# Kernel optimization log

Hardware: AMD Instinct MI355X
Metric: run time of the kernel (lower is better)

Reference implementation:

```python
"""Hybrid decoder layer with parallel head groups (Hymba-style), NoPE, pre-RMSNorm and Gemma-3n-style per-layer input embeddings.

One layer = one mixer sub-layer:
  h = RMSNorm(x)
  [A-group columns | B-group columns] = h @ W_in   (single combined input projection)
  A: gated DeltaNet (short causal conv on q/k/v, L2-normed q/k, per-head data-dependent decay, delta rule), chunked,
     per-head output RMSNorm, times SiLU(z_A)
  B: DSA-style sparse attention: lightning indexer I[t,s] = sum_h w[t,h] relu(q_idx[t,h].k_idx[s]), causal top-k key
     selection, gathered-key softmax attention with QK-norm (NoPE, GQA), times SiLU(z_B)
  x = x + concat([o_A, o_B]) @ W_out
  x = x + (p[i] @ W_ple) * sigmoid(RMSNorm(x) @ W_gate + b_gate)
Inputs: x (BATCH, SEQ, D_MODEL), p (DEPTH, BATCH, SEQ, 256), per-layer weights stacked on a leading DEPTH axis.
Output: (BATCH, SEQ, D_MODEL).
"""
import jax, jax.numpy as jnp
from jax import lax
import numpy as np

D_MODEL = 1024
BATCH = 4
SEQ = 4096
DEPTH = 1

PLE_DIM = 256
EPS = 1e-6
A_HEADS = 4
A_DK = 128
A_DV = 128
A_CONV = 4
A_CHUNK = 64
A_WIDTH = A_HEADS * A_DV
A_CONV_CH = 2 * A_HEADS * A_DK + A_WIDTH
B_HEADS = 8
B_KV_HEADS = 2
B_HD = 64
B_WIDTH = B_HEADS * B_HD
IDX_HEADS = 8
IDX_DIM = 128
TOPK_MAX = 256
Q_BLOCK = 128

MIX_WIDTH = A_WIDTH + B_WIDTH
IN_SIZES = (
    A_HEADS * A_DK,
    A_HEADS * A_DK,
    A_WIDTH,
    A_WIDTH,
    A_HEADS,
    A_HEADS,
    B_WIDTH,
    B_KV_HEADS * B_HD,
    B_KV_HEADS * B_HD,
    B_WIDTH,
    IDX_HEADS * IDX_DIM,
    IDX_DIM,
    IDX_HEADS,
)
IN_WIDTH = sum(IN_SIZES)
IN_OFFSETS = tuple(int(s) for s in np.cumsum(IN_SIZES)[:-1])


def rms_norm(x, gain):
    xf = x.astype(jnp.float32)
    y = xf * lax.rsqrt(jnp.mean(xf * xf, axis=-1, keepdims=True) + EPS)
    return (y * gain.astype(jnp.float32)).astype(x.dtype)


def l2_norm(x):
    return x * lax.rsqrt(jnp.sum(x * x, axis=-1, keepdims=True) + EPS)


def causal_dwconv(x, w):
    c = x.shape[-1]
    return lax.conv_general_dilated(
        x, w[:, None, :].astype(x.dtype), window_strides=(1,), padding=[(A_CONV - 1, 0)],
        dimension_numbers=('NWC', 'WIO', 'NWC'), feature_group_count=c)


def gated_delta_rule_chunked(q, k, v, g, beta):
    """S_t = exp(g_t)(I - b_t k_t k_t^T) S_{t-1} + b_t k_t v_t^T ; o_t = S_t^T q_t.
    q,k [B,L,H,DK], v [B,L,H,DV], g (log decay <= 0), beta [B,L,H]; float32. Returns [B,L,H,DV]."""
    bn, seq_len, nh, dk = q.shape
    dv = v.shape[-1]
    c = A_CHUNK
    nc = seq_len // c

    def chunks(t):
        t = jnp.moveaxis(t, 2, 1)
        return t.reshape(bn, nh, nc, c, *t.shape[3:])

    q, k, v, g, beta = chunks(q), chunks(k), chunks(v), chunks(g), chunks(beta)
    g_cum = jnp.cumsum(g, axis=-1)
    tril = jnp.tril(jnp.ones((c, c), dtype=bool))
    strict = jnp.tril(jnp.ones((c, c), dtype=bool), -1)
    diff = g_cum[..., :, None] - g_cum[..., None, :]
    decay = jnp.where(tril, jnp.exp(jnp.where(tril, diff, 0.0)), 0.0)
    k_beta = k * beta[..., None]
    v_beta = v * beta[..., None]
    eye = jnp.eye(c, dtype=jnp.float32)
    kkt = jnp.einsum('bhncd,bhnsd->bhncs', k_beta, k) * decay
    a_mat = eye + jnp.where(strict, kkt, 0.0)
    t_mat = lax.linalg.triangular_solve(a_mat, jnp.broadcast_to(eye, a_mat.shape),
                                        left_side=True, lower=True, unit_diagonal=True)
    value = jnp.einsum('bhncs,bhnse->bhnce', t_mat, v_beta)
    k_cumdecay = jnp.einsum('bhncs,bhnsd->bhncd', t_mat, k_beta * jnp.exp(g_cum)[..., None])
    attn_intra = jnp.einsum('bhncd,bhnsd->bhncs', q, k) * decay
    q_decay = q * jnp.exp(g_cum)[..., None]
    k_decay = k * jnp.exp(g_cum[..., -1:] - g_cum)[..., None]
    g_last = jnp.exp(g_cum[..., -1])

    def step(state, inp):
        qd, kd, val, kcd, att, gl = inp
        v_new = val - jnp.einsum('bhcd,bhde->bhce', kcd, state)
        o = jnp.einsum('bhcd,bhde->bhce', qd, state) + jnp.einsum('bhcs,bhse->bhce', att, v_new)
        state = state * gl[..., None, None] + jnp.einsum('bhcd,bhce->bhde', kd, v_new)
        return state, o

    xs = tuple(jnp.moveaxis(t, 2, 0) for t in (q_decay, k_decay, value, k_cumdecay, attn_intra, g_last))
    s0 = jnp.zeros((bn, nh, dk, dv), jnp.float32)
    _, o = lax.scan(step, s0, xs)
    return o.transpose(1, 0, 3, 2, 4).reshape(bn, seq_len, nh, dv)


def dsa_sparse_attention(q, k, v, iq, ik, iw):
    """q [B,L,HB,D] (normed), k/v [B,L,G,D], iq [B,L,HI,DI], ik [B,L,DI], iw [B,L,HI]. Returns [B,L,B_WIDTH]."""
    bn, seq_len = q.shape[:2]
    n_sel = min(TOPK_MAX, seq_len // 4)
    n_blocks = seq_len // Q_BLOCK
    rep = B_HEADS // B_KV_HEADS
    qg = q.reshape(bn, seq_len, B_KV_HEADS, rep, B_HD)
    key_pos = jnp.arange(seq_len)
    scale = B_HD ** -0.5
    gather = jax.vmap(lambda tb, ib: tb[ib])

    def block(i):
        start = i * Q_BLOCK
        q_b = lax.dynamic_slice_in_dim(qg, start, Q_BLOCK, axis=1)
        iq_b = lax.dynamic_slice_in_dim(iq, start, Q_BLOCK, axis=1)
        iw_b = lax.dynamic_slice_in_dim(iw, start, Q_BLOCK, axis=1)
        q_pos = start + jnp.arange(Q_BLOCK)
        logits = jnp.einsum('bqhd,bsd->bqhs', iq_b, ik)
        score = jnp.einsum('bqh,bqhs->bqs', iw_b.astype(jnp.float32),
                           jax.nn.relu(logits.astype(jnp.float32)))
        causal = key_pos[None, :] <= q_pos[:, None]
        score = jnp.where(causal[None], score, -jnp.inf)
        _, idx = lax.top_k(score, n_sel)
        k_sel = gather(k, idx)
        v_sel = gather(v, idx)
        s = jnp.einsum('bqgrd,bqkgd->bqgrk', q_b, k_sel).astype(jnp.float32) * scale
        valid = idx <= q_pos[None, :, None]
        s = jnp.where(valid[:, :, None, None, :], s, -jnp.inf)
        prob = jax.nn.softmax(s, axis=-1).astype(v.dtype)
        o = jnp.einsum('bqgrk,bqkgd->bqgrd', prob, v_sel)
        return o.reshape(bn, Q_BLOCK, B_WIDTH)

    out = lax.map(block, jnp.arange(n_blocks))
    return out.transpose(1, 0, 2, 3).reshape(bn, seq_len, B_WIDTH)


def setup_inputs(seed: int = 0) -> dict:
    key = jax.random.key(seed)
    ks = jax.random.split(key, 16)
    f32 = jnp.float32
    x = jax.random.normal(ks[0], (BATCH, SEQ, D_MODEL), f32)
    p = jax.random.normal(ks[1], (DEPTH, BATCH, SEQ, PLE_DIM), f32)
    attn_norm_w = 1.0 + 0.02 * jax.random.normal(ks[2], (DEPTH, D_MODEL), f32)
    w_in = jax.random.normal(ks[3], (DEPTH, D_MODEL, IN_WIDTH), f32) * D_MODEL ** -0.5
    conv_w = jax.random.normal(ks[4], (DEPTH, A_CONV, A_CONV_CH), f32) * A_CONV ** -0.5
    a_log = jnp.log(jax.random.uniform(ks[5], (DEPTH, A_HEADS), f32, minval=1.0, maxval=16.0))
    dt = jnp.exp(jax.random.uniform(ks[6], (DEPTH, A_HEADS), f32,
                                    minval=float(np.log(1e-3)), maxval=float(np.log(1e-1))))
    dt_bias = dt + jnp.log(-jnp.expm1(-dt))
    a_out_norm_w = 1.0 + 0.02 * jax.random.normal(ks[7], (DEPTH, A_DV), f32)
    b_q_norm_w = 1.0 + 0.02 * jax.random.normal(ks[8], (DEPTH, B_HD), f32)
    b_k_norm_w = 1.0 + 0.02 * jax.random.normal(ks[9], (DEPTH, B_HD), f32)
    w_out = jax.random.normal(ks[10], (DEPTH, MIX_WIDTH, D_MODEL), f32) * MIX_WIDTH ** -0.5
    w_ple = jax.random.normal(ks[11], (DEPTH, PLE_DIM, D_MODEL), f32) * PLE_DIM ** -0.5
    ple_gate_norm_w = 1.0 + 0.02 * jax.random.normal(ks[12], (DEPTH, D_MODEL), f32)
    w_ple_gate = jax.random.normal(ks[13], (DEPTH, D_MODEL, D_MODEL), f32) * D_MODEL ** -0.5
    b_ple_gate = 0.01 * jax.random.normal(ks[14], (DEPTH, D_MODEL), f32)
    return {"x": x, "p": p, "attn_norm_w": attn_norm_w, "w_in": w_in, "conv_w": conv_w,
            "a_log": a_log, "dt_bias": dt_bias, "a_out_norm_w": a_out_norm_w,
            "b_q_norm_w": b_q_norm_w, "b_k_norm_w": b_k_norm_w, "w_out": w_out,
            "w_ple": w_ple, "ple_gate_norm_w": ple_gate_norm_w, "w_ple_gate": w_ple_gate,
            "b_ple_gate": b_ple_gate}


def reference(x, p, attn_norm_w, w_in, conv_w, a_log, dt_bias, a_out_norm_w, b_q_norm_w,
              b_k_norm_w, w_out, w_ple, ple_gate_norm_w, w_ple_gate, b_ple_gate):
    bn, seq_len, _ = x.shape
    f32 = jnp.float32
    for i in range(DEPTH):
        h = rms_norm(x, attn_norm_w[i])
        proj = h @ w_in[i]
        (a_q, a_k, a_v, a_z, a_b, a_a, b_q, b_k, b_v, b_z,
         i_q, i_k, i_w) = jnp.split(proj, IN_OFFSETS, axis=-1)

        qkv = jax.nn.silu(causal_dwconv(jnp.concatenate([a_q, a_k, a_v], axis=-1), conv_w[i]))
        aq, ak, av = jnp.split(qkv, (A_HEADS * A_DK, 2 * A_HEADS * A_DK), axis=-1)
        aq = l2_norm(aq.astype(f32).reshape(bn, seq_len, A_HEADS, A_DK)) * (A_DK ** -0.5)
        ak = l2_norm(ak.astype(f32).reshape(bn, seq_len, A_HEADS, A_DK))
        av = av.astype(f32).reshape(bn, seq_len, A_HEADS, A_DV)
        beta = jax.nn.sigmoid(a_b.astype(f32))
        g = -jnp.exp(a_log[i].astype(f32)) * jax.nn.softplus(a_a.astype(f32) + dt_bias[i].astype(f32))
        o_a = gated_delta_rule_chunked(aq, ak, av, g, beta)
        o_a = rms_norm(o_a, a_out_norm_w[i]).reshape(bn, seq_len, A_WIDTH).astype(x.dtype)
        o_a = o_a * jax.nn.silu(a_z)

        bq = rms_norm(b_q.reshape(bn, seq_len, B_HEADS, B_HD), b_q_norm_w[i])
        bk = rms_norm(b_k.reshape(bn, seq_len, B_KV_HEADS, B_HD), b_k_norm_w[i])
        bv = b_v.reshape(bn, seq_len, B_KV_HEADS, B_HD)
        iq = i_q.reshape(bn, seq_len, IDX_HEADS, IDX_DIM)
        iw = i_w * (IDX_HEADS ** -0.5 * IDX_DIM ** -0.5)
        o_b = dsa_sparse_attention(bq, bk, bv, iq, i_k, iw) * jax.nn.silu(b_z)

        x = x + jnp.concatenate([o_a, o_b], axis=-1) @ w_out[i]

        gate = jax.nn.sigmoid(rms_norm(x, ple_gate_norm_w[i]) @ w_ple_gate[i] + b_ple_gate[i])
        x = x + (p[i] @ w_ple[i]) * gate
    return x
```

## Files before the change

### kernel.hip

```cpp
#include <hip/hip_runtime.h>
#include <hip/hip_cooperative_groups.h>
#include <cstdio>
namespace cg = cooperative_groups;

typedef unsigned short u16;
typedef unsigned int u32;
typedef unsigned long long u64;
using bf16x8 = __attribute__((ext_vector_type(8))) short;
using f32x16 = __attribute__((ext_vector_type(16))) float;
using f32x4 = __attribute__((ext_vector_type(4))) float;
using u32x4 = __attribute__((ext_vector_type(4))) unsigned;
#define DI __device__ __forceinline__
#define MFMA32(a, b, c) __builtin_amdgcn_mfma_f32_32x32x16_bf16((a), (b), (c), 0, 0, 0)
#define MFMA16(a, b, c) __builtin_amdgcn_mfma_f32_16x16x32_bf16((a), (b), (c), 0, 0, 0)

constexpr int T_ = 16384;
constexpr float EPS = 1e-6f;

constexpr size_t OFF_WT_IN = 0;
constexpr size_t OFF_WT_OUT = OFF_WT_IN + (size_t)4608 * 1024 * 2;
constexpr size_t OFF_WT_GATE = OFF_WT_OUT + (size_t)1024 * 1024 * 2;
constexpr size_t OFF_WT_PLE = OFF_WT_GATE + (size_t)1024 * 1024 * 2;
constexpr size_t OFF_PB = OFF_WT_PLE + (size_t)1024 * 256 * 2;
constexpr size_t OFF_SUMSQ = OFF_PB + (size_t)T_ * 256 * 2;
constexpr size_t OFF_QKV = OFF_SUMSQ + (size_t)T_ * 4;
constexpr size_t OFF_MIXA = OFF_QKV;
constexpr size_t OFF_AZ = OFF_QKV + (size_t)T_ * 1536 * 2;
constexpr size_t OFF_BQ = OFF_AZ + (size_t)T_ * 512 * 2;
constexpr size_t OFF_BKV = OFF_BQ + (size_t)T_ * 512 * 2;
constexpr size_t OFF_BZ = OFF_BKV + (size_t)T_ * 256 * 2;
constexpr size_t OFF_IQ = OFF_BZ + (size_t)T_ * 512 * 2;
constexpr size_t OFF_IK = OFF_IQ + (size_t)T_ * 1024 * 2;
constexpr size_t OFF_SMALL = OFF_IK + (size_t)T_ * 128 * 2;
constexpr size_t OFF_H = OFF_SMALL + (size_t)T_ * 16 * 4;
constexpr size_t OFF_WNEG = OFF_H;
constexpr size_t OFF_KDT = OFF_WNEG + (size_t)1024 * 8192 * 2;
constexpr size_t OFF_UT = OFF_H + (size_t)T_ * 1024 * 2;
constexpr size_t OFF_QD = OFF_UT + (size_t)1024 * 8192 * 2;
constexpr size_t OFF_ATT = OFF_QD + (size_t)1024 * 8192 * 2;
constexpr size_t OFF_GL = OFF_ATT + (size_t)1024 * 4096 * 2;
constexpr size_t OFF_BAR = OFF_GL + 4096;
constexpr size_t OFF_MIXB = OFF_BAR + 16384;
constexpr size_t WS_END = OFF_MIXB + (size_t)T_ * 512 * 2;
constexpr size_t OFF_X1 = OFF_AZ;
constexpr size_t OFF_X1B = OFF_X1 + (size_t)T_ * 1024 * 4;
static_assert(OFF_X1B + (size_t)T_ * 1024 * 2 <= OFF_UT, "x1 alias overlaps live data");
static_assert(WS_END <= (size_t)256 * 1024 * 1024, "ws too small");
constexpr size_t OOFF_HST = 0;
constexpr size_t OOFF_VNT = OOFF_HST + (size_t)1024 * 16384 * 2;
constexpr size_t OOFF_IDX = OOFF_VNT + (size_t)1024 * 8192 * 2;
static_assert(OOFF_IDX + (size_t)T_ * 256 * 2 <= (size_t)T_ * 1024 * 4, "d_out scratch");

constexpr int LDS_BYTES = 72 * 1024;

struct Params {
  const float *x, *p, *attn_norm_w, *w_in, *conv_w, *a_log, *dt_bias, *a_out_norm_w, *b_q_norm_w, *b_k_norm_w,
      *w_out, *w_ple, *ple_gate_norm_w, *w_ple_gate, *b_ple_gate;
  float* out;
  char* ws;
};

DI int otid() { int t = threadIdx.x; asm volatile("" : "+v"(t)); return t; }
DI float dpp_xor1(float v) { return __int_as_float(__builtin_amdgcn_update_dpp(0, __float_as_int(v), 0xB1, 0xF, 0xF, true)); }
DI float dpp_xor2(float v) { return __int_as_float(__builtin_amdgcn_update_dpp(0, __float_as_int(v), 0x4E, 0xF, 0xF, true)); }
DI float dpp_xor8(float v) { return __int_as_float(__builtin_amdgcn_update_dpp(0, __float_as_int(v), 0x128, 0xF, 0xF, true)); }
using u32x2 = __attribute__((ext_vector_type(2))) unsigned;
DI void nt_st1(void* p, u32 a) { __builtin_nontemporal_store(a, (u32*)p); }
DI void nt_st2(void* p, u32 a, u32 b) { u32x2 v = {a, b}; __builtin_nontemporal_store(v, (u32x2*)p); }
DI void nt_st4(void* p, uint4 o) { u32x4 v = {o.x, o.y, o.z, o.w}; __builtin_nontemporal_store(v, (u32x4*)p); }
DI u32x4 nt_ld4(const void* p) { return __builtin_nontemporal_load((const u32x4*)p); }
DI u16 f2bf(float x) { u32 u = __float_as_uint(x); u += 0x7fffu + ((u >> 16) & 1u); return (u16)(u >> 16); }
DI float bf2f(u16 v) { return __uint_as_float(((u32)v) << 16); }
DI u32 pack2(float a, float b) { return (u32)f2bf(a) | ((u32)f2bf(b) << 16); }
DI float bflo(u32 v) { return __uint_as_float(v << 16); }
DI float bfhi(u32 v) { return __uint_as_float(v & 0xffff0000u); }
DI float sigmoidf_(float x) { return 1.f / (1.f + __expf(-x)); }
DI float siluf_(float x) { return x / (1.f + __expf(-x)); }
DI f32x16 zero16() { f32x16 z; for (int i = 0; i < 16; ++i) z[i] = 0.f; return z; }
DI f32x4 zero4() { f32x4 z; for (int i = 0; i < 4; ++i) z[i] = 0.f; return z; }


#define XB_TMO      128
#define XB_XCNT(j)  (256  + 64 * (j))
#define XB_XSUB(j)  (1280 + 64 * (j))
#define XB_XGEN(j)  (2304 + 64 * (j))
#define XB_TOP      3328
#define XB_TOPGEN   3392
#define XCD_BAR_WORDS 3456
#define XB_SPIN_CAP (1u << 22)
#define LAS __attribute__((address_space(3)))
DI unsigned xb_ld(unsigned* p) { return __hip_atomic_load(p, __ATOMIC_RELAXED, __HIP_MEMORY_SCOPE_AGENT); }
DI unsigned xb_add(unsigned* p, unsigned v) { return __hip_atomic_fetch_add(p, v, __ATOMIC_RELAXED, __HIP_MEMORY_SCOPE_AGENT); }
DI unsigned xb_xcc_id() { return (unsigned)__builtin_amdgcn_s_getreg((3 << 11) | 20) & 0xFu; }
#define XB_SPIN(cond, bar) do { unsigned _sp = 0; while (cond) { __builtin_amdgcn_s_sleep(1); \
    if ((++_sp & 255u) == 0u) { if (xb_ld(&(bar)[XB_TMO])) break; if (_sp > XB_SPIN_CAP) { atomicAdd(&(bar)[XB_TMO], 1u); break; } } } } while (0)
struct XcdBarrier { unsigned* bar; unsigned x; volatile LAS unsigned* st; };
DI XcdBarrier xcd_barrier_post(unsigned* bar, volatile LAS unsigned* st) {
  XcdBarrier b; b.bar = bar; b.x = xb_xcc_id(); b.st = st;
  if (threadIdx.x == 0) (void)xb_add(&bar[XB_XCNT(b.x)], 1u);
  return b;
}
DI void xcd_barrier_complete(unsigned* bar, unsigned x, unsigned& nloc, unsigned& nx) {
  const unsigned G = gridDim.x * gridDim.y * gridDim.z;
  unsigned sum, cnt, mine, sp = 0u;
  for (;;) {
    sum = 0u; cnt = 0u; mine = 0u;
#pragma unroll
    for (unsigned j = 0; j < 16; ++j) { const unsigned c = xb_ld(&bar[XB_XCNT(j)]); sum += c; cnt += (c > 0u) ? 1u : 0u; mine = (j == x) ? c : mine; }
    if (sum == G) break;
    __builtin_amdgcn_s_sleep(1);
    if ((++sp & 255u) == 0u) { if (xb_ld(&bar[XB_TMO])) break; if (sp > XB_SPIN_CAP) { atomicAdd(&bar[XB_TMO], 1u); break; } }
  }
  nloc = mine > 0u ? mine : 1u; nx = cnt > 0u ? cnt : 1u;
}
DI void xcd_barrier(const XcdBarrier& b) {
  asm volatile("s_waitcnt vmcnt(0)" ::: "memory");
  __syncthreads();
  if (threadIdx.x == 0) {
    unsigned* bar = b.bar;
    __builtin_amdgcn_s_waitcnt(0);
    unsigned nloc = b.st[0], nx = b.st[1];
    if (nloc == 0u) { xcd_barrier_complete(bar, b.x, nloc, nx); b.st[0] = nloc; b.st[1] = nx; }
    const unsigned old = xb_add(&bar[XB_XSUB(b.x)], 1u);
    const unsigned gen = old / nloc;
    if (old + 1u == (gen + 1u) * nloc) {
      __builtin_amdgcn_fence(__ATOMIC_RELEASE, "agent");
      asm volatile("s_waitcnt vmcnt(0)" ::: "memory");
      const unsigned og = xb_add(&bar[XB_TOP], 1u);
      const unsigned tg = og / nx;
      if (og + 1u == (tg + 1u) * nx) xb_add(&bar[XB_TOPGEN], 1u);
      else XB_SPIN(xb_ld(&bar[XB_TOPGEN]) == tg, bar);
      __builtin_amdgcn_fence(__ATOMIC_ACQUIRE, "agent");
      xb_add(&bar[XB_XGEN(b.x)], 1u);
      asm volatile("s_waitcnt vmcnt(0)" ::: "memory");
    } else {
      XB_SPIN(xb_ld(&bar[XB_XGEN(b.x)]) == gen, bar);
      __builtin_amdgcn_fence(__ATOMIC_ACQUIRE, "agent");
      asm volatile("s_waitcnt vmcnt(0)" ::: "memory");
    }
  }
  __syncthreads();
}

template <bool SCALE>
DI void transpose_w(const float* __restrict__ W, int ldw, int K, int NP, int NV, u16* __restrict__ wt,
                    const float* __restrict__ scale, bool remap, size_t gtid, size_t gsz) {
  const int kchunks = K / 8;
  for (size_t it = gtid; it < (size_t)NP * kchunks; it += gsz) {
    int j = (int)(it % NP), kc = (int)(it / NP);
    uint4 o = make_uint4(0, 0, 0, 0);
    if (j < NV) {
      int src = j;
      if (remap) src = j < 2048 ? j : (j < 4480 ? j + 8 : (j < 4488 ? 2048 + (j - 4480) : j));
// ... 205 lines not shown
DI int perm16(int x) { return (x & 3) | ((x & 8) >> 1) | ((x & 4) << 1); }

DI void ka1_item(const Params& P, int ch, char* lds) {
  const int tid = otid(), lane = tid & 63, wave = tid >> 6, hh = lane >> 5, l31 = lane & 31;
  const int b = ch >> 8, h = (ch >> 6) & 3, n = ch & 63;
  const int tok0 = b * 4096 + n * 64;
  char* ws = P.ws;
  u16* QV = (u16*)lds;
  u16* Ks = (u16*)(lds + 18432);
  u16* KBT = (u16*)(lds + 18432 + 17408);
  float* Am = (float*)(lds + 18432 + 17408 + 18432);
  u16* Tm = Ks;
  float* sm = (float*)(lds + 18432 + 17408 + 18432 + 16384);
  const u16* QKV = (const u16*)(ws + OFF_QKV);
  const float* SMALL = (const float*)(ws + OFF_SMALL);
  u16* QD = (u16*)(ws + OFF_QD) + (size_t)ch * 8192;
  u16* ATT = (u16*)(ws + OFF_ATT) + (size_t)ch * 4096;
  u16* KDT = (u16*)(ws + OFF_KDT) + (size_t)ch * 8192;
  u16* WNEG = (u16*)(ws + OFF_WNEG) + (size_t)ch * 8192;
  u16* UT = (u16*)(ws + OFF_UT) + (size_t)ch * 8192;
  __syncthreads();
  if (wave == 0) {
    float ab = SMALL[(size_t)(tok0 + lane) * 16 + h];
    float aa = SMALL[(size_t)(tok0 + lane) * 16 + 4 + h];
    float beta = sigmoidf_(ab);
    float xs = aa + P.dt_bias[h];
    float sp = fmaxf(xs, 0.f) + log1pf(__expf(-fabsf(xs)));
    float g = -__expf(P.a_log[h]) * sp;
#pragma unroll
    for (int d = 1; d < 64; d <<= 1) { float t = __shfl_up(g, d); if (lane >= d) g += t; }
    float glast = __shfl(g, 63);
    sm[lane] = g; sm[64 + lane] = beta; sm[128 + lane] = __expf(g); sm[192 + lane] = __expf(glast - g);
  }
  __syncthreads();
  const float* cw = P.conv_w;
  {
    const int cq = h * 128 + 2 * lane, ck = 512 + cq;
    float wq[4][2], wk[4][2];
#pragma unroll
    for (int j = 0; j < 4; ++j) {
      wq[j][0] = cw[j * 1536 + cq]; wq[j][1] = cw[j * 1536 + cq + 1];
      wk[j][0] = cw[j * 1536 + ck]; wk[j][1] = cw[j * 1536 + ck + 1];
    }
    const int i0 = wave * 16;
    float xq[3][2], xk[3][2];
#pragma unroll
    for (int j = 0; j < 3; ++j) {
      int pos = n * 64 + i0 - 3 + j;
      u32 vq = 0, vk = 0;
      if (pos >= 0) {
        const u16* rp = QKV + (size_t)(tok0 + i0 - 3 + j) * 1536;
        vq = *(const u32*)(rp + cq); vk = *(const u32*)(rp + ck);
      }
      xq[j][0] = bflo(vq); xq[j][1] = bfhi(vq); xk[j][0] = bflo(vk); xk[j][1] = bfhi(vk);
    }
    u32 rq_[16], rk_[16];
#pragma unroll
    for (int ii = 0; ii < 16; ++ii) {
      const u16* rp = QKV + (size_t)(tok0 + i0 + ii) * 1536;
      rq_[ii] = *(const u32*)(rp + cq); rk_[ii] = *(const u32*)(rp + ck);
    }
#pragma unroll
    for (int ii = 0; ii < 16; ++ii) {
      const int i = i0 + ii;
      const u32 vq = rq_[ii], vk = rk_[ii];
      float cq0 = bflo(vq), cq1 = bfhi(vq), ck0 = bflo(vk), ck1 = bfhi(vk);
      float yq0 = wq[0][0] * xq[0][0] + wq[1][0] * xq[1][0] + wq[2][0] * xq[2][0] + wq[3][0] * cq0;
      float yq1 = wq[0][1] * xq[0][1] + wq[1][1] * xq[1][1] + wq[2][1] * xq[2][1] + wq[3][1] * cq1;
      float yk0 = wk[0][0] * xk[0][0] + wk[1][0] * xk[1][0] + wk[2][0] * xk[2][0] + wk[3][0] * ck0;
      float yk1 = wk[0][1] * xk[0][1] + wk[1][1] * xk[1][1] + wk[2][1] * xk[2][1] + wk[3][1] * ck1;
      xq[0][0] = xq[1][0]; xq[0][1] = xq[1][1]; xq[1][0] = xq[2][0]; xq[1][1] = xq[2][1]; xq[2][0] = cq0; xq[2][1] = cq1;
      xk[0][0] = xk[1][0]; xk[0][1] = xk[1][1]; xk[1][0] = xk[2][0]; xk[1][1] = xk[2][1]; xk[2][0] = ck0; xk[2][1] = ck1;
      yq0 = siluf_(yq0); yq1 = siluf_(yq1); yk0 = siluf_(yk0); yk1 = siluf_(yk1);
      float sq = yq0 * yq0 + yq1 * yq1, sk = yk0 * yk0 + yk1 * yk1;
#pragma unroll
      for (int d = 1; d < 64; d <<= 1) { sq += __shfl_xor(sq, d); sk += __shfl_xor(sk, d); }
      const float rq = rsqrtf(sq + EPS) * 0.08838834764831845f, rk = rsqrtf(sk + EPS);
      yq0 *= rq; yq1 *= rq; yk0 *= rk; yk1 *= rk;
      *(u32*)(QV + i * 136 + 2 * lane) = pack2(yq0, yq1);
      *(u32*)(Ks + i * 136 + 2 * lane) = pack2(yk0, yk1);
      KBT[(2 * lane) * 72 + i] = f2bf(yk0);
      KBT[(2 * lane + 1) * 72 + i] = f2bf(yk1);
      const float eg = sm[128 + i];
      nt_st1(QD + i * 128 + 2 * lane, pack2(yq0 * eg, yq1 * eg));
    }
  }
  __syncthreads();
  {
    const int mt = wave & 1, nt = wave >> 1;
    f32x16 akk = zero16(), aqk = zero16();
#pragma unroll
    for (int s = 0; s < 8; ++s) {
      const int kof = 16 * s + 8 * hh;
      bf16x8 aq = *(const bf16x8*)(QV + (32 * mt + l31) * 136 + kof);
      bf16x8 ak = *(const bf16x8*)(Ks + (32 * mt + l31) * 136 + kof);
      bf16x8 bk = *(const bf16x8*)(Ks + (32 * nt + l31) * 136 + kof);
      akk = MFMA32(ak, bk, akk);
      aqk = MFMA32(aq, bk, aqk);
    }
    const int j = 32 * nt + l31;
    const float gj = sm[j];
#pragma unroll
    for (int r = 0; r < 16; ++r) {
      const int i = 32 * mt + (r & 3) + 8 * (r >> 2) + 4 * hh;
      const float gi = sm[i], bi = sm[64 + i];
      const float dec = (j <= i) ? __expf(gi - gj) : 0.f;
      Am[i * 64 + j] = (j < i) ? bi * akk[r] * dec : 0.f;
      ATT[i * 64 + j] = f2bf(aqk[r] * dec);
    }
  }
  {
    const int dk = tid >> 1, th = tid & 1;
    u16* kr = KBT + dk * 72 + th * 32;
#pragma unroll
    for (int g2 = 0; g2 < 2; ++g2) {
      u16 ov[16];
#pragma unroll
      for (int x = 0; x < 16; ++x) {
        const int tok = th * 32 + g2 * 16 + x;
        const float kv = bf2f(kr[g2 * 16 + x]);
        ov[perm16(x)] = f2bf(kv * sm[192 + tok]);
        kr[g2 * 16 + x] = f2bf(kv * sm[64 + tok] * sm[128 + tok]);
      }
      uint4 o0, o1;
      o0.x = ov[0] | ((u32)ov[1] << 16); o0.y = ov[2] | ((u32)ov[3] << 16); o0.z = ov[4] | ((u32)ov[5] << 16); o0.w = ov[6] | ((u32)ov[7] << 16);
      o1.x = ov[8] | ((u32)ov[9] << 16); o1.y = ov[10] | ((u32)ov[11] << 16); o1.z = ov[12] | ((u32)ov[13] << 16); o1.w = ov[14] | ((u32)ov[15] << 16);
      nt_st4(KDT + dk * 64 + th * 32 + g2 * 16, o0);
      nt_st4(KDT + dk * 64 + th * 32 + g2 * 16 + 8, o1);
    }
  }
  __syncthreads();
  {
    u16* VBT = QV;
    const int cv = 1024 + h * 128 + 2 * lane;
    float wv[4][2];
#pragma unroll
    for (int j = 0; j < 4; ++j) { wv[j][0] = cw[j * 1536 + cv]; wv[j][1] = cw[j * 1536 + cv + 1]; }
    const int i0 = wave * 16;
    float xv[3][2];
#pragma unroll
    for (int j = 0; j < 3; ++j) {
      int pos = n * 64 + i0 - 3 + j;
      u32 vv = 0;
      if (pos >= 0) vv = *(const u32*)(QKV + (size_t)(tok0 + i0 - 3 + j) * 1536 + cv);
      xv[j][0] = bflo(vv); xv[j][1] = bfhi(vv);
    }
    u32 rv_[16];
#pragma unroll
    for (int ii = 0; ii < 16; ++ii) rv_[ii] = *(const u32*)(QKV + (size_t)(tok0 + i0 + ii) * 1536 + cv);
#pragma unroll
    for (int ii = 0; ii < 16; ++ii) {
      const int i = i0 + ii;
      const u32 vv = rv_[ii];
      float c0 = bflo(vv), c1 = bfhi(vv);
      float y0 = wv[0][0] * xv[0][0] + wv[1][0] * xv[1][0] + wv[2][0] * xv[2][0] + wv[3][0] * c0;
      float y1 = wv[0][1] * xv[0][1] + wv[1][1] * xv[1][1] + wv[2][1] * xv[2][1] + wv[3][1] * c1;
      xv[0][0] = xv[1][0]; xv[0][1] = xv[1][1]; xv[1][0] = xv[2][0]; xv[1][1] = xv[2][1]; xv[2][0] = c0; xv[2][1] = c1;
      const float bi = sm[64 + i];
      VBT[(2 * lane) * 72 + i] = f2bf(siluf_(y0) * bi);
      VBT[(2 * lane + 1) * 72 + i] = f2bf(siluf_(y1) * bi);
    }
  }
  if (wave == 0) {
    float Tc[63];
#pragma unroll
    for (int i = 0; i < 64; ++i) {
      float a = (i == lane) ? 1.f : 0.f;
#pragma unroll
      for (int j = 0; j < i; ++j) a -= Am[i * 64 + j] * Tc[j];
      if (i < 63) Tc[i] = a;
      Tm[i * 72 + lane] = f2bf(a);
      if ((i & 3) == 3) __builtin_amdgcn_sched_barrier(0);
    }
  }
  __syncthreads();
  {
    const u16* VBT = QV;
    f32x16 c0 = zero16(), c1 = zero16(), d0 = zero16(), d1 = zero16();
#pragma unroll
    for (int s = 0; s < 4; ++s) {
      const int kof = 16 * s + 8 * hh;
      bf16x8 t0 = *(const bf16x8*)(Tm + l31 * 72 + kof);
      bf16x8 t1 = *(const bf16x8*)(Tm + (32 + l31) * 72 + kof);
      bf16x8 a = *(const bf16x8*)(KBT + (32 * wave + l31) * 72 + kof);
      bf16x8 bv = *(const bf16x8*)(VBT + (32 * wave + l31) * 72 + kof);
      c0 = MFMA32(a, t0, c0);
      c1 = MFMA32(a, t1, c1);
      d0 = MFMA32(t0, bv, d0);
      d1 = MFMA32(t1, bv, d1);
    }
#pragma unroll
    for (int rg = 0; rg < 4; ++rg) {
      const int dkpos = 16 * (2 * wave + (rg >> 1)) + 8 * hh + 4 * (rg & 1);
      uint2 o;
      o.x = pack2(-c0[4 * rg], -c0[4 * rg + 1]); o.y = pack2(-c0[4 * rg + 2], -c0[4 * rg + 3]);
      nt_st2(WNEG + (l31) * 128 + dkpos, o.x, o.y);
      o.x = pack2(-c1[4 * rg], -c1[4 * rg + 1]); o.y = pack2(-c1[4 * rg + 2], -c1[4 * rg + 3]);
      nt_st2(WNEG + (32 + l31) * 128 + dkpos, o.x, o.y);
      const int dv = 32 * wave + l31;
      o.x = pack2(d0[4 * rg], d0[4 * rg + 1]); o.y = pack2(d0[4 * rg + 2], d0[4 * rg + 3]);
      nt_st2(UT + rg * 1024 + dv * 8 + 4 * hh, o.x, o.y);
      o.x = pack2(d1[4 * rg], d1[4 * rg + 1]); o.y = pack2(d1[4 * rg + 2], d1[4 * rg + 3]);
      nt_st2(UT + (4 + rg) * 1024 + dv * 8 + 4 * hh, o.x, o.y);
    }
    if (tid == 0) ((float*)(ws + OFF_GL))[ch] = sm[128 + 63];
  }
}

#define ATT_UNROLL 4
typedef __bf16 bf2_t __attribute__((ext_vector_type(2)));
DI float fdot2(u32 a, u32 b, float c) { return __builtin_amdgcn_fdot2_f32_bf16(__builtin_bit_cast(bf2_t, a), __builtin_bit_cast(bf2_t, b), c, false); }
DI float dot8(const uint4& k, const u32* q, float acc) {
  acc = fdot2(k.x, q[0], acc);
  acc = fdot2(k.y, q[1], acc);
  acc = fdot2(k.z, q[2], acc);
  acc = fdot2(k.w, q[3], acc);
  return acc;
}

DI void kb2_query(const Params& P, int t, float* Sw, const u16* idxp) {
  const int lane = otid() & 63;
  char* ws = P.ws;
  const int b = t >> 12, pos = t & 4095;
  const int nvalid = pos + 1 < 256 ? pos + 1 : 256;
  const bool uselist = pos >= 255;
  const u16* BKVb = (const u16*)(ws + OFF_BKV) + (size_t)b * 4096 * 256;
  float inv;
  {
    const int l15 = lane & 15, g4 = lane >> 4;
    bf16x8 qf[4];
    {
      const u16* qrow = (const u16*)(ws + OFF_BQ) + (size_t)t * 512;
#pragma unroll
      for (int s = 0; s < 4; ++s) {
        bf16x8 z = {0, 0, 0, 0, 0, 0, 0, 0};
        if (l15 < 8 && (l15 >> 2) == (s >> 1)) z = *(const bf16x8*)(qrow + l15 * 64 + 32 * (s & 1) + 8 * g4);
        qf[s] = z;
      }
    }
    float sum = 0.f;
#pragma unroll 4
    for (int tau = 0; tau < 16; ++tau) {
      const int slotA = 16 * tau + l15;
      int kidx = uselist ? (int)idxp[slotA] : slotA;
      if (slotA >= nvalid) kidx = 0;
      const u16* row = BKVb + (size_t)kidx * 256 + 8 * g4;
      bf16x8 ka[4];
#pragma unroll
      for (int s = 0; s < 4; ++s) ka[s] = *(const bf16x8*)(row + 32 * s);
      f32x4 c = zero4();
#pragma unroll
      for (int s = 0; s < 4; ++s) c = MFMA16(ka[s], qf[s], c);
#pragma unroll
      for (int r = 0; r < 4; ++r) {
        const int slot = 16 * tau + 4 * g4 + r;
        const float pe = (slot < nvalid) ? __expf(c[r]) : 0.f;
        sum += pe;
        if (l15 < 8) Sw[slot * 8 + l15] = pe;
      }
    }
    sum += __shfl_xor(sum, 16); sum += __shfl_xor(sum, 32);
    inv = 1.f / sum;
  }
  const int dc = (lane & 3) | (((lane >> 3) & 1) << 2);
  const int ks = ((lane >> 2) & 1) | ((lane >> 4) << 1);
  float o[8][8];
#pragma unroll
  for (int hd = 0; hd < 8; ++hd)
#pragma unroll
    for (int d = 0; d < 8; ++d) o[hd][d] = 0.f;
#pragma unroll ATT_UNROLL
  for (int it = 0; it < 32; ++it) {
    const int slot = it * 8 + ks;
    int kidx = uselist ? (int)idxp[slot] : slot;
    if (slot >= nvalid) kidx = 0;
    const u16* row = BKVb + (size_t)kidx * 256;
    const uint4 v0 = *(const uint4*)(row + 128 + dc * 8);
    const uint4 v1 = *(const uint4*)(row + 192 + dc * 8);
    const f32x4 pa = *(const f32x4*)(Sw + slot * 8);
    const f32x4 pb = *(const f32x4*)(Sw + slot * 8 + 4);
    float f0[8] = {bflo(v0.x), bfhi(v0.x), bflo(v0.y), bfhi(v0.y), bflo(v0.z), bfhi(v0.z), bflo(v0.w), bfhi(v0.w)};
    float f1[8] = {bflo(v1.x), bfhi(v1.x), bflo(v1.y), bfhi(v1.y), bflo(v1.z), bfhi(v1.z), bflo(v1.w), bfhi(v1.w)};
#pragma unroll
    for (int r = 0; r < 4; ++r) {
#pragma unroll
      for (int d = 0; d < 8; ++d) { o[r][d] += pa[r] * f0[d]; o[4 + r][d] += pb[r] * f1[d]; }
    }
  }
  float o4[4][8];
  {
    const bool up = ks & 4;
#pragma unroll
    for (int i = 0; i < 4; ++i)
#pragma unroll
      for (int d = 0; d < 8; ++d) { float keep = up ? o[4 + i][d] : o[i][d]; float send = up ? o[i][d] : o[4 + i][d]; o4[i][d] = keep + __shfl_xor(send, 32); }
  }
  float o2[2][8];
  {
    const bool up = ks & 2;
#pragma unroll
    for (int i = 0; i < 2; ++i)
#pragma unroll
      for (int d = 0; d < 8; ++d) { float keep = up ? o4[2 + i][d] : o4[i][d]; float send = up ? o4[i][d] : o4[2 + i][d]; o2[i][d] = keep + __shfl_xor(send, 16); }
  }
  float o1[8];
  {
    const bool up = ks & 1;
#pragma unroll
    for (int d = 0; d < 8; ++d) { float keep = up ? o2[1][d] : o2[0][d]; float send = up ? o2[0][d] : o2[1][d]; o1[d] = keep + __shfl_xor(send, 4); }
  }
  const float invh = __shfl(inv, ks);
  const u16* bz = (const u16*)(ws + OFF_BZ) + (size_t)t * 512 + ks * 64 + dc * 8;
  uint4 zz = *(const uint4*)bz;
  float zf[8] = {bflo(zz.x), bfhi(zz.x), bflo(zz.y), bfhi(zz.y), bflo(zz.z), bfhi(zz.z), bflo(zz.w), bfhi(zz.w)};
  uint4 ov;
  ov.x = pack2(o1[0] * invh * siluf_(zf[0]), o1[1] * invh * siluf_(zf[1]));
  ov.y = pack2(o1[2] * invh * siluf_(zf[2]), o1[3] * invh * siluf_(zf[3]));
  ov.z = pack2(o1[4] * invh * siluf_(zf[4]), o1[5] * invh * siluf_(zf[5]));
  ov.w = pack2(o1[6] * invh * siluf_(zf[6]), o1[7] * invh * siluf_(zf[7]));
  nt_st4((u16*)(ws + OFF_MIXB) + (size_t)t * 512 + ks * 64 + dc * 8, ov);
}

DI void kb_item(const Params& P, int item, char* lds) {
  const int tid = otid();
  const int lane = tid & 63, wave = __builtin_amdgcn_readfirstlane(tid >> 6), hh = lane >> 5, l31 = lane & 31;
  const int b = item & 3, qt = 1023 - (item >> 2), t0 = qt * 4;
  char* ws = P.ws;
  float* Sl = (float*)lds;
  u16* myidx = (u16*)(lds + wave * 16384);
  float* mySw = (float*)(lds + wave * 16384 + 1024);
  if (t0 + 3 < 255) {
    __syncthreads();
    kb2_query(P, b * 4096 + t0 + wave, mySw, myidx);
    return;
  }
  const u16* IQ = (const u16*)(ws + OFF_IQ);
  const u16* IK = (const u16*)(ws + OFF_IK);
  const float* SMALL = (const float*)(ws + OFF_SMALL);
  const int T0 = b * 4096 + t0;
  __syncthreads();
  {
    bf16x8 af[8];
    const u16* src = IQ + (size_t)(T0 + ((l31 >> 2) & 1) + 2 * ((l31 >> 4) & 1)) * 1024 + ((l31 & 3) + 4 * ((l31 >> 3) & 1)) * 128 + 8 * hh;
#pragma unroll
    for (int s = 0; s < 8; ++s) af[s] = *(const bf16x8*)(src + 16 * s);
    float wv[16];
#pragma unroll
    for (int r = 0; r < 16; ++r) wv[r] = SMALL[(size_t)(T0 + hh + 2 * (r >> 3)) * 16 + 8 + (r & 3) + 4 * ((r >> 2) & 1)] * 0.03125f;
    const int ntile = (t0 + 4 + 31) >> 5;
    const u16* kbase = IK + (size_t)b * 128 * 4096 + lane * 8;
    const int nmine = ntile > wave ? (ntile - wave + 3) >> 2 : 0;
    bf16x8 c0[8], c1[8];
    {
      const int k0 = wave, k1 = nmine > 1 ? wave + 4 : wave;
      if (nmine > 0) {
#pragma unroll
        for (int s = 0; s < 8; ++s) { c0[s] = *(const bf16x8*)(kbase + (size_t)k0 * 4096 + 512 * s); c1[s] = *(const bf16x8*)(kbase + (size_t)k1 * 4096 + 512 * s); }
      }
    }
    for (int j = 0; j < nmine; j += 2) {
      const int kt0 = wave + 4 * j, kt1 = kt0 + 4;
      const bool has1 = j + 1 < nmine;
      bf16x8 n0[8], n1[8];
      {
        const int ka = j + 2 < nmine ? kt0 + 8 : kt0, kb2 = j + 3 < nmine ? kt0 + 12 : kt0;
#pragma unroll
        for (int s = 0; s < 8; ++s) { n0[s] = *(const bf16x8*)(kbase + (size_t)ka * 4096 + 512 * s); n1[s] = *(const bf16x8*)(kbase + (size_t)kb2 * 4096 + 512 * s); }
      }
      f32x16 acc0 = zero16(), acc1 = zero16();
#pragma unroll
      for (int s = 0; s < 8; ++s) { acc0 = MFMA32(af[s], c0[s], acc0); acc1 = MFMA32(af[s], c1[s], acc1); }
#pragma unroll
      for (int s = 0; s < 8; ++s) { c0[s] = n0[s]; c1[s] = n1[s]; }
      float sa0 = 0.f, sa1 = 0.f, sb0 = 0.f, sb1 = 0.f;
#pragma unroll
      for (int i = 0; i < 8; ++i) {
        sa0 += wv[i] * fmaxf(acc0[i], 0.f); sa1 += wv[8 + i] * fmaxf(acc0[8 + i], 0.f);
        sb0 += wv[i] * fmaxf(acc1[i], 0.f); sb1 += wv[8 + i] * fmaxf(acc1[8 + i], 0.f);
      }
      Sl[hh * 4096 + kt0 * 32 + l31] = sa0;
      Sl[(hh + 2) * 4096 + kt0 * 32 + l31] = sa1;
      if (has1) {
        Sl[hh * 4096 + kt1 * 32 + l31] = sb0;
        Sl[(hh + 2) * 4096 + kt1 * 32 + l31] = sb1;
      }
    }
  }
  __syncthreads();
  const int pos = t0 + wave;
  if (pos >= 255) {
    const int nchunk = (pos >> 10) + 1;
    u32 key[64];
#pragma unroll
    for (int c4 = 0; c4 < 4; ++c4) {
      if (c4 < nchunk) {
#pragma unroll
        for (int ii = 0; ii < 16; ++ii) {
          const int i = c4 * 16 + ii;
          const int idx = lane + 64 * i;
          float v = Sl[wave * 4096 + idx] + 0.0f;
          u32 u = __float_as_uint(v);
          u = (u & 0x80000000u) ? ~u : (u | 0x80000000u);
          key[i] = (idx <= pos) ? u : 0u;
// ... 55 lines not shown
        if (c4 < nchunk) {
#pragma unroll
          for (int ii = 0; ii < 16; ++ii) {
            const int i = c4 * 16 + ii;
            const u32 bit = (key[i] >= Pv) ? (1u << (i & 31)) : 0u;
            if (i < 32) mlo |= bit; else mhi |= bit;
          }
        }
      }
      const int cnt = __popc(mlo) + __popc(mhi);
      int incl = cnt;
#pragma unroll
      for (int d = 1; d < 64; d <<= 1) { const int tv = __shfl_up(incl, d); if (lane >= d) incl += tv; }
      int off = incl - cnt;
      while (mlo) { const int i = __ffs((int)mlo) - 1; out[off++] = (u16)(lane + 64 * i); mlo &= mlo - 1u; }
      while (mhi) { const int i = __ffs((int)mhi) - 1; out[off++] = (u16)(lane + 64 * (32 + i)); mhi &= mhi - 1u; }
    } else {
    int off = 0, eqseen = 0;
    const u64 ltmask = (1ull << lane) - 1ull;
#pragma unroll
    for (int c4 = 0; c4 < 4; ++c4) {
      if (c4 < nchunk) {
#pragma unroll
        for (int ii = 0; ii < 16; ++ii) {
          const int i = c4 * 16 + ii;
          const bool gt = key[i] > Pv, eq = key[i] == Pv;
          const u64 meq = __ballot(eq);
          const int rank = eqseen + __popcll(meq & ltmask);
          const bool sel = gt || (eq && rank < need);
          const u64 ms = __ballot(sel);
          if (sel) out[off + __popcll(ms & ltmask)] = (u16)(lane + 64 * i);
          off += __popcll(ms);
          eqseen += __popcll(meq);
          if ((ii & 3) == 3) __builtin_amdgcn_sched_barrier(0);
        }
      }
    }
    }
  }
  kb2_query(P, T0 + wave, mySw, myidx);
}

constexpr int KB_SPLIT = 1536;
DI int pull_item(unsigned* ctr, char* lds) {
  volatile LAS unsigned* slot = (volatile LAS unsigned*)(lds + LDS_BYTES - 8);
  __syncthreads();
  if (threadIdx.x == 0) *slot = __hip_atomic_fetch_add(ctr, 1u, __ATOMIC_RELAXED, __HIP_MEMORY_SCOPE_AGENT);
  __syncthreads();
  return (int)*slot;
}
DI void phase2(const Params& P, char* lds) {
  for (int it = blockIdx.x; it < 1024; it += gridDim.x) ka1_item(P, it, lds);
  if ((gridDim.x & 3) == 0) {
    const int bb = blockIdx.x & 3;
    unsigned* ctr = (unsigned*)(P.ws + OFF_BAR) + 16 * bb;
    for (;;) {
      const int k = pull_item(ctr, lds);
      if (k >= KB_SPLIT / 4) break;
      kb_item(P, 4 * k + bb, lds);
    }
  } else {
    for (int it = blockIdx.x; it < KB_SPLIT; it += gridDim.x) kb_item(P, it, lds);
  }
}

DI void ka2_scan(const Params& P, int bh, char* lds) {
  const int tid = otid(), lane = tid & 63, wave = tid >> 6, hh = lane >> 5, l31 = lane & 31;
  char* ws = P.ws;
  const int dv = 32 * wave + l31;
  const u16* WNEG = (const u16*)(ws + OFF_WNEG) + (size_t)bh * 64 * 8192;
  const u16* KDT = (const u16*)(ws + OFF_KDT) + (size_t)bh * 64 * 8192;
  const u16* UT = (const u16*)(ws + OFF_UT) + (size_t)bh * 64 * 8192 + dv * 8 + 4 * hh;
  const float* GL = (const float*)(ws + OFF_GL) + bh * 64;
  u16* HST = (u16*)((char*)P.out + OOFF_HST) + (size_t)bh * 64 * 16384 + dv * 8 + 4 * hh;
  u16* VNT = (u16*)((char*)P.out + OOFF_VNT) + (size_t)bh * 64 * 8192 + dv * 8 + 4 * hh;
  const int wbase = (tid >> 4) * 272 + ((tid & 15) << 4);
  const int kbase = 17408 + (tid >> 3) * 144 + ((tid & 7) << 4);
  u32x4 sw[4], sk[4];
  uint2 un[8];
  float gln;
  __syncthreads();
#pragma unroll
  for (int i = 0; i < 4; ++i) {
    sw[i] = nt_ld4(WNEG + (size_t)(tid + 256 * i) * 8);
    sk[i] = nt_ld4(KDT + (size_t)(tid + 256 * i) * 8);
  }
#pragma unroll
  for (int i = 0; i < 8; ++i) un[i] = *(const uint2*)(UT + i * 1024);
  gln = GL[0];
#pragma unroll
  for (int i = 0; i < 4; ++i) { *(u32x4*)(lds + wbase + i * 4352) = sw[i]; *(u32x4*)(lds + kbase + i * 4608) = sk[i]; }
  __syncthreads();
  f32x16 S[4];
#pragma unroll
  for (int m = 0; m < 4; ++m) S[m] = zero16();
  for (int n = 0; n < 64; ++n) {
    const char* buf = lds + (n & 1) * 35840;
    char* nbuf = lds + ((n + 1) & 1) * 35840;
    f32x16 vn[2];
#pragma unroll
    for (int tt = 0; tt < 2; ++tt) {
#pragma unroll
      for (int rg = 0; rg < 4; ++rg) {
        const uint2 u = un[4 * tt + rg];
        vn[tt][4 * rg] = bflo(u.x); vn[tt][4 * rg + 1] = bfhi(u.x); vn[tt][4 * rg + 2] = bflo(u.y); vn[tt][4 * rg + 3] = bfhi(u.y);
      }
    }
    const float gl = gln;
    if (n + 1 < 64) {
      const size_t o = (size_t)(n + 1) * 8192;
#pragma unroll
      for (int i = 0; i < 4; ++i) {
        sw[i] = nt_ld4(WNEG + o + (size_t)(tid + 256 * i) * 8);
        sk[i] = nt_ld4(KDT + o + (size_t)(tid + 256 * i) * 8);
      }
#pragma unroll
      for (int i = 0; i < 8; ++i) un[i] = *(const uint2*)(UT + o + i * 1024);
      gln = GL[n + 1];
    }
    u16* hst = HST + (size_t)n * 16384;
    u16* vnt = VNT + (size_t)n * 8192;
#pragma unroll
    for (int m = 0; m < 4; ++m) {
      u32 pk[8];
#pragma unroll
      for (int r = 0; r < 8; ++r) pk[r] = pack2(S[m][2 * r], S[m][2 * r + 1]);
#pragma unroll
      for (int rg = 0; rg < 4; ++rg) nt_st2(hst + (4 * m + rg) * 1024, pk[2 * rg], pk[2 * rg + 1]);
      u32x4 f0 = {pk[0], pk[1], pk[2], pk[3]}, f1 = {pk[4], pk[5], pk[6], pk[7]};
      const bf16x8 sf0 = __builtin_bit_cast(bf16x8, f0), sf1 = __builtin_bit_cast(bf16x8, f1);
#pragma unroll
      for (int tt = 0; tt < 2; ++tt) {
        bf16x8 a0 = *(const bf16x8*)(buf + (l31 * 272 + 16 * hh) + (tt * 8704 + 32 * (2 * m)));
        bf16x8 a1 = *(const bf16x8*)(buf + (l31 * 272 + 16 * hh) + (tt * 8704 + 32 * (2 * m + 1)));
        vn[tt] = MFMA32(a0, sf0, vn[tt]);
        vn[tt] = MFMA32(a1, sf1, vn[tt]);
      }
      __builtin_amdgcn_sched_barrier(0);
    }
    bf16x8 vf[4];
#pragma unroll
    for (int tt = 0; tt < 2; ++tt) {
      u32 pk[8];
#pragma unroll
      for (int r = 0; r < 8; ++r) pk[r] = pack2(vn[tt][2 * r], vn[tt][2 * r + 1]);
#pragma unroll
      for (int rg = 0; rg < 4; ++rg) nt_st2(vnt + (4 * tt + rg) * 1024, pk[2 * rg], pk[2 * rg + 1]);
      u32x4 f0 = {pk[0], pk[1], pk[2], pk[3]}, f1 = {pk[4], pk[5], pk[6], pk[7]};
      vf[2 * tt] = __builtin_bit_cast(bf16x8, f0);
      vf[2 * tt + 1] = __builtin_bit_cast(bf16x8, f1);
    }
#pragma unroll
    for (int m = 0; m < 4; ++m) {
#pragma unroll
      for (int r = 0; r < 16; ++r) S[m][r] *= gl;
    }
#pragma unroll
    for (int ks = 0; ks < 4; ++ks) {
#pragma unroll
      for (int m = 0; m < 4; ++m) {
        bf16x8 a = *(const bf16x8*)(buf + 17408 + (l31 * 144 + 16 * hh) + (m * 4608 + 32 * ks));
        S[m] = MFMA32(a, vf[ks], S[m]);
      }
      __builtin_amdgcn_sched_barrier(0);
    }
    if (n + 1 < 64) {
#pragma unroll
      for (int i = 0; i < 4; ++i) { *(u32x4*)(nbuf + wbase + i * 4352) = sw[i]; *(u32x4*)(nbuf + kbase + i * 4608) = sk[i]; }
    }
    __syncthreads();
  }
}

DI void phase3(const Params& P, char* lds) {
  const int G = gridDim.x;
  const int nscan = G > 32 ? 16 : 0;
  int first = KB_SPLIT + (int)blockIdx.x - nscan, stride = G - nscan;
  if ((int)blockIdx.x < 16 || nscan == 0) {
    for (int bh = blockIdx.x; bh < 16; bh += G) ka2_scan(P, bh, lds);
    if (nscan) first = 4096;
  }
  if (nscan && (G & 3) == 0) {
    if ((int)blockIdx.x >= 16) {
      const int bb = blockIdx.x & 3;
      unsigned* ctr = (unsigned*)(P.ws + OFF_BAR) + 64 + 16 * bb;
      for (;;) {
        const int k = KB_SPLIT / 4 + pull_item(ctr, lds);
        if (k >= 1024) break;
        kb_item(P, 4 * k + bb, lds);
      }
    }
  } else {
    for (int it = first; it < 4096; it += stride) kb_item(P, it, lds);
  }
}

DI void phase4(const Params& P, char* lds) {
  const int tid4 = otid(), lane = tid4 & 63, wave = tid4 >> 6, l15 = lane & 15, g4 = lane >> 4;
  char* ws = P.ws;
  float nw[8];
#pragma unroll
  for (int nt = 0; nt < 8; ++nt) nw[nt] = P.a_out_norm_w[16 * nt + l15];
  for (int ch = blockIdx.x; ch < 1024; ch += gridDim.x) {
    const int b = ch >> 8, h = (ch >> 6) & 3, n = ch & 63;
    const int tok0 = b * 4096 + n * 64;
    const u16* QD = (const u16*)(ws + OFF_QD) + (size_t)ch * 8192;
    const u16* ATT = (const u16*)(ws + OFF_ATT) + (size_t)ch * 4096;
    const u16* HST = (const u16*)((const char*)P.out + OOFF_HST) + (size_t)ch * 16384;
    const u16* VNT = (const u16*)((const char*)P.out + OOFF_VNT) + (size_t)ch * 8192;
    __syncthreads();
    {
      u32x4 st[12];
#pragma unroll
      for (int i = 0; i < 8; ++i) st[i] = *(const u32x4*)(HST + (size_t)(tid4 + 256 * i) * 8);
#pragma unroll
      for (int i = 0; i < 4; ++i) st[8 + i] = *(const u32x4*)(VNT + (size_t)(tid4 + 256 * i) * 8);
#pragma unroll
      for (int i = 0; i < 8; ++i) *(u32x4*)(lds + (tid4 + 256 * i) * 16) = st[i];
#pragma unroll
      for (int i = 0; i < 4; ++i) *(u32x4*)(lds + 32768 + (tid4 + 256 * i) * 16) = st[8 + i];
    }
    __syncthreads();
    const u16* HSl = (const u16*)lds;
    const u16* VNl = (const u16*)(lds + 32768);
    f32x4 acc[8];
#pragma unroll
    for (int nt = 0; nt < 8; ++nt) acc[nt] = zero4();
#pragma unroll
    for (int ks = 0; ks < 4; ++ks) {
      bf16x8 a = *(const bf16x8*)(QD + (16 * wave + l15) * 128 + 32 * ks + 8 * g4);
#pragma unroll
      for (int nt = 0; nt < 8; ++nt) {
        bf16x8 bb = *(const bf16x8*)(HSl + (4 * ks + g4) * 1024 + (16 * nt + l15) * 8);
        acc[nt] = MFMA16(a, bb, acc[nt]);
      }
    }
#pragma unroll
    for (int ks = 0; ks < 2; ++ks) {
      bf16x8 a = *(const bf16x8*)(ATT + (16 * wave + l15) * 64 + 32 * ks + 8 * g4);
#pragma unroll
      for (int nt = 0; nt < 8; ++nt) {
        bf16x8 bb = *(const bf16x8*)(VNl + (4 * ks + g4) * 1024 + (16 * nt + l15) * 8);
        acc[nt] = MFMA16(a, bb, acc[nt]);
      }
    }
    float zg[4][8];
#pragma unroll
    for (int r = 0; r < 4; ++r) {
      const u16* az = (const u16*)(ws + OFF_AZ) + (size_t)(tok0 + 16 * wave + 4 * g4 + r) * 512 + h * 128;
#pragma unroll
      for (int nt = 0; nt < 8; ++nt) zg[r][nt] = bf2f(az[16 * nt + l15]);
    }
#pragma unroll
    for (int r = 0; r < 4; ++r) {
      float ss = 0.f;
#pragma unroll
      for (int nt = 0; nt < 8; ++nt) ss += acc[nt][r] * acc[nt][r];
      ss += __shfl_xor(ss, 1); ss += __shfl_xor(ss, 2); ss += __shfl_xor(ss, 4); ss += __shfl_xor(ss, 8);
      const float rs = rsqrtf(ss * (1.f / 128.f) + EPS);
      const int t = tok0 + 16 * wave + 4 * g4 + r;
      u16* mix = (u16*)(ws + OFF_MIXA) + (size_t)t * 512 + h * 128;
#pragma unroll
      for (int nt = 0; nt < 8; ++nt) {
        const int dv = 16 * nt + l15;
        mix[dv] = f2bf(acc[nt][r] * rs * nw[nt] * siluf_(zg[r][nt]));
      }
    }
  }
}

DI void phase5(const Params& P, char* lds) {
  char* ws = P.ws;
  const u16* MIXA = (const u16*)(ws + OFF_MIXA);
  const u16* MIXB = (const u16*)(ws + OFF_MIXB);
  const u16* WT = (const u16*)(ws + OFF_WT_OUT);
  float* X1 = (float*)(ws + OFF_X1);
  u16* X1B = (u16*)(ws + OFF_X1B);
  float* SS = (float*)(ws + OFF_SUMSQ);
  const int lane = otid() & 63, wave = otid() >> 6;
  const int wm = wave & 1, wn = wave >> 1, l31 = lane & 31, hh = lane >> 5;
  const bool xswz = (gridDim.x & 7) == 0;
  const int xq = blockIdx.x >> 3, xn = gridDim.x >> 3, xx = blockIdx.x & 7;
  for (int tile = xswz ? xq : (int)blockIdx.x; tile < (xswz ? 64 : 512); tile += (xswz ? xn : (int)gridDim.x)) {
    const int mt = xswz ? 8 * xx + (tile & 7) : (tile >> 3), nt = xswz ? (tile >> 3) : (tile & 7);
    f32x16 acc[4][2];
#pragma unroll
// ... 159 lines not shown
```

Baseline: 968.1 us.

## Use regular cached stores/loads for scratch and map phase-4 chunks to XCD-affine blocks

All nontemporal stores and loads of intermediate scratch buffers (QD, KDT, WNEG, UT, HST, VNT, MIXB) become ordinary cached accesses, so later phases can hit these values in L2 or MALL. Phase 4 also remaps chunk indices when the grid has 512 blocks, giving each block the chunks whose (batch, head) pairs were likely produced on the same XCD. The aim is to cut HBM round trips for producer-consumer data. In exchange, cached stores may evict other useful lines, and the affinity only helps if earlier phases used the same block-to-XCD placement.

```diff
diff --git a/kernel.hip b/kernel.hip
--- a/kernel.hip
+++ b/kernel.hip
@@ -64,11 +64,6 @@
 DI float dpp_xor1(float v) { return __int_as_float(__builtin_amdgcn_update_dpp(0, __float_as_int(v), 0xB1, 0xF, 0xF, true)); }
 DI float dpp_xor2(float v) { return __int_as_float(__builtin_amdgcn_update_dpp(0, __float_as_int(v), 0x4E, 0xF, 0xF, true)); }
 DI float dpp_xor8(float v) { return __int_as_float(__builtin_amdgcn_update_dpp(0, __float_as_int(v), 0x128, 0xF, 0xF, true)); }
-using u32x2 = __attribute__((ext_vector_type(2))) unsigned;
-DI void nt_st1(void* p, u32 a) { __builtin_nontemporal_store(a, (u32*)p); }
-DI void nt_st2(void* p, u32 a, u32 b) { u32x2 v = {a, b}; __builtin_nontemporal_store(v, (u32x2*)p); }
-DI void nt_st4(void* p, uint4 o) { u32x4 v = {o.x, o.y, o.z, o.w}; __builtin_nontemporal_store(v, (u32x4*)p); }
-DI u32x4 nt_ld4(const void* p) { return __builtin_nontemporal_load((const u32x4*)p); }
 DI u16 f2bf(float x) { u32 u = __float_as_uint(x); u += 0x7fffu + ((u >> 16) & 1u); return (u16)(u >> 16); }
 DI float bf2f(u16 v) { return __uint_as_float(((u32)v) << 16); }
 DI u32 pack2(float a, float b) { return (u32)f2bf(a) | ((u32)f2bf(b) << 16); }
@@ -440,7 +435,7 @@
       KBT[(2 * lane) * 72 + i] = f2bf(yk0);
       KBT[(2 * lane + 1) * 72 + i] = f2bf(yk1);
       const float eg = sm[128 + i];
-      nt_st1(QD + i * 128 + 2 * lane, pack2(yq0 * eg, yq1 * eg));
+      *(u32*)(QD + i * 128 + 2 * lane) = pack2(yq0 * eg, yq1 * eg);
     }
   }
   __syncthreads();
@@ -483,8 +478,8 @@
       uint4 o0, o1;
       o0.x = ov[0] | ((u32)ov[1] << 16); o0.y = ov[2] | ((u32)ov[3] << 16); o0.z = ov[4] | ((u32)ov[5] << 16); o0.w = ov[6] | ((u32)ov[7] << 16);
       o1.x = ov[8] | ((u32)ov[9] << 16); o1.y = ov[10] | ((u32)ov[11] << 16); o1.z = ov[12] | ((u32)ov[13] << 16); o1.w = ov[14] | ((u32)ov[15] << 16);
-      nt_st4(KDT + dk * 64 + th * 32 + g2 * 16, o0);
-      nt_st4(KDT + dk * 64 + th * 32 + g2 * 16 + 8, o1);
+      *(uint4*)(KDT + dk * 64 + th * 32 + g2 * 16) = o0;
+      *(uint4*)(KDT + dk * 64 + th * 32 + g2 * 16 + 8) = o1;
     }
   }
   __syncthreads();
@@ -552,14 +547,14 @@
       const int dkpos = 16 * (2 * wave + (rg >> 1)) + 8 * hh + 4 * (rg & 1);
       uint2 o;
       o.x = pack2(-c0[4 * rg], -c0[4 * rg + 1]); o.y = pack2(-c0[4 * rg + 2], -c0[4 * rg + 3]);
-      nt_st2(WNEG + (l31) * 128 + dkpos, o.x, o.y);
+      *(uint2*)(WNEG + (l31) * 128 + dkpos) = o;
       o.x = pack2(-c1[4 * rg], -c1[4 * rg + 1]); o.y = pack2(-c1[4 * rg + 2], -c1[4 * rg + 3]);
-      nt_st2(WNEG + (32 + l31) * 128 + dkpos, o.x, o.y);
+      *(uint2*)(WNEG + (32 + l31) * 128 + dkpos) = o;
       const int dv = 32 * wave + l31;
       o.x = pack2(d0[4 * rg], d0[4 * rg + 1]); o.y = pack2(d0[4 * rg + 2], d0[4 * rg + 3]);
-      nt_st2(UT + rg * 1024 + dv * 8 + 4 * hh, o.x, o.y);
+      *(uint2*)(UT + rg * 1024 + dv * 8 + 4 * hh) = o;
       o.x = pack2(d1[4 * rg], d1[4 * rg + 1]); o.y = pack2(d1[4 * rg + 2], d1[4 * rg + 3]);
-      nt_st2(UT + (4 + rg) * 1024 + dv * 8 + 4 * hh, o.x, o.y);
+      *(uint2*)(UT + (4 + rg) * 1024 + dv * 8 + 4 * hh) = o;
     }
     if (tid == 0) ((float*)(ws + OFF_GL))[ch] = sm[128 + 63];
   }
@@ -676,7 +671,7 @@
   ov.y = pack2(o1[2] * invh * siluf_(zf[2]), o1[3] * invh * siluf_(zf[3]));
   ov.z = pack2(o1[4] * invh * siluf_(zf[4]), o1[5] * invh * siluf_(zf[5]));
   ov.w = pack2(o1[6] * invh * siluf_(zf[6]), o1[7] * invh * siluf_(zf[7]));
-  nt_st4((u16*)(ws + OFF_MIXB) + (size_t)t * 512 + ks * 64 + dc * 8, ov);
+  *(uint4*)((u16*)(ws + OFF_MIXB) + (size_t)t * 512 + ks * 64 + dc * 8) = ov;
 }
 
 DI void kb_item(const Params& P, int item, char* lds) {
@@ -898,8 +893,8 @@
   __syncthreads();
 #pragma unroll
   for (int i = 0; i < 4; ++i) {
-    sw[i] = nt_ld4(WNEG + (size_t)(tid + 256 * i) * 8);
-    sk[i] = nt_ld4(KDT + (size_t)(tid + 256 * i) * 8);
+    sw[i] = *(const u32x4*)(WNEG + (size_t)(tid + 256 * i) * 8);
+    sk[i] = *(const u32x4*)(KDT + (size_t)(tid + 256 * i) * 8);
   }
 #pragma unroll
   for (int i = 0; i < 8; ++i) un[i] = *(const uint2*)(UT + i * 1024);
@@ -927,8 +922,8 @@
       const size_t o = (size_t)(n + 1) * 8192;
 #pragma unroll
       for (int i = 0; i < 4; ++i) {
-        sw[i] = nt_ld4(WNEG + o + (size_t)(tid + 256 * i) * 8);
-        sk[i] = nt_ld4(KDT + o + (size_t)(tid + 256 * i) * 8);
+        sw[i] = *(const u32x4*)(WNEG + o + (size_t)(tid + 256 * i) * 8);
+        sk[i] = *(const u32x4*)(KDT + o + (size_t)(tid + 256 * i) * 8);
       }
 #pragma unroll
       for (int i = 0; i < 8; ++i) un[i] = *(const uint2*)(UT + o + i * 1024);
@@ -942,7 +937,7 @@
 #pragma unroll
       for (int r = 0; r < 8; ++r) pk[r] = pack2(S[m][2 * r], S[m][2 * r + 1]);
 #pragma unroll
-      for (int rg = 0; rg < 4; ++rg) nt_st2(hst + (4 * m + rg) * 1024, pk[2 * rg], pk[2 * rg + 1]);
+      for (int rg = 0; rg < 4; ++rg) *(uint2*)(hst + (4 * m + rg) * 1024) = make_uint2(pk[2 * rg], pk[2 * rg + 1]);
       u32x4 f0 = {pk[0], pk[1], pk[2], pk[3]}, f1 = {pk[4], pk[5], pk[6], pk[7]};
       const bf16x8 sf0 = __builtin_bit_cast(bf16x8, f0), sf1 = __builtin_bit_cast(bf16x8, f1);
 #pragma unroll
@@ -961,7 +956,7 @@
 #pragma unroll
       for (int r = 0; r < 8; ++r) pk[r] = pack2(vn[tt][2 * r], vn[tt][2 * r + 1]);
 #pragma unroll
-      for (int rg = 0; rg < 4; ++rg) nt_st2(vnt + (4 * tt + rg) * 1024, pk[2 * rg], pk[2 * rg + 1]);
+      for (int rg = 0; rg < 4; ++rg) *(uint2*)(vnt + (4 * tt + rg) * 1024) = make_uint2(pk[2 * rg], pk[2 * rg + 1]);
       u32x4 f0 = {pk[0], pk[1], pk[2], pk[3]}, f1 = {pk[4], pk[5], pk[6], pk[7]};
       vf[2 * tt] = __builtin_bit_cast(bf16x8, f0);
       vf[2 * tt + 1] = __builtin_bit_cast(bf16x8, f1);
@@ -1017,7 +1012,9 @@
   float nw[8];
 #pragma unroll
   for (int nt = 0; nt < 8; ++nt) nw[nt] = P.a_out_norm_w[16 * nt + l15];
-  for (int ch = blockIdx.x; ch < 1024; ch += gridDim.x) {
+  const bool aff = gridDim.x == 512;
+  for (int it4 = aff ? 0 : (int)blockIdx.x; it4 < (aff ? 2 : 1024); it4 += (aff ? 1 : (int)gridDim.x)) {
+    const int ch = aff ? (((int)blockIdx.x & 7) + 8 * it4) * 64 + ((int)blockIdx.x >> 3) : it4;
     const int b = ch >> 8, h = (ch >> 6) & 3, n = ch & 63;
     const int tok0 = b * 4096 + n * 64;
     const u16* QD = (const u16*)(ws + OFF_QD) + (size_t)ch * 8192;
```

Measured after the change: 961.1 us. About the same (-0.7%).
